# Optimization experiments

Hardware: AMD Instinct MI355X
Metric: run time of the kernel (lower is better)

Reference implementation:

```python
import jax, jax.numpy as jnp
from jax import lax

D_MODEL = 2048
BATCH = 8
SEQ = 2048
DEPTH = 2
DEC_BATCH = 128
DEC_SEQ = 4
PAST_LEN = 8192

N_A_LAYERS = DEPTH // 2
N_B_LAYERS = DEPTH - N_A_LAYERS
N_META = 16
A_HEADS = 4
A_DV = D_MODEL // A_HEADS
A_DK = A_DV // 2
A_CHUNK = 128
A_GATE_CAP = 15.0
A_IN_COLS = 2 * A_HEADS * A_DK + 2 * A_HEADS * A_DV + 2 * A_HEADS
B_HEADS = 32
B_DH = D_MODEL // B_HEADS
B_KV_HEADS = 4
B_GROUP = B_HEADS // B_KV_HEADS
WINDOW = 128
B_BLOCK = 128
D_FF = ((8 * D_MODEL // 3 + 255) // 256) * 256
EPS = 1e-6


def rms_norm(x, g):
    xf = x.astype(jnp.float32)
    y = xf * lax.rsqrt(jnp.mean(xf * xf, axis=-1, keepdims=True) + EPS)
    return (y * g.astype(jnp.float32)).astype(x.dtype)


def swiglu_ffn(x, w_in, w_out):
    g, u = jnp.split(x @ w_in, 2, axis=-1)
    return (jax.nn.silu(g) * u) @ w_out


def alibi_slopes():
    h = jnp.arange(1, B_HEADS + 1, dtype=jnp.float32)
    return jnp.exp2(-8.0 * h / B_HEADS).reshape(B_KV_HEADS, B_GROUP)


def mlstm_project(xn, w_in, b_gate):
    bsz, t = xn.shape[0], xn.shape[1]
    p = xn @ w_in
    qk = A_HEADS * A_DK
    hv = A_HEADS * A_DV
    cuts = [qk, 2 * qk, 2 * qk + hv, 2 * qk + 2 * hv, 2 * qk + 2 * hv + A_HEADS]
    q, k, v, o, ig, fg = jnp.split(p, cuts, axis=-1)
    q = q.reshape(bsz, t, A_HEADS, A_DK)
    k = k.reshape(bsz, t, A_HEADS, A_DK) * (A_DK ** -0.5)
    v = v.reshape(bsz, t, A_HEADS, A_DV)
    gates = jnp.concatenate([ig, fg], axis=-1).astype(jnp.float32) + b_gate.astype(jnp.float32)
    gates = A_GATE_CAP * jnp.tanh(gates / A_GATE_CAP)
    ig, fg = jnp.split(gates, 2, axis=-1)
    return q, k, v, o, ig, jax.nn.log_sigmoid(fg)


def mlstm_chunk(carry, inp):
    c_prev, n_prev, m_prev = carry
    q, k, v, ig, log_f = inp
    q = q.astype(jnp.float32)
    k = k.astype(jnp.float32)
    v = v.astype(jnp.float32)
    L = q.shape[1]
    b = jnp.cumsum(log_f, axis=1).transpose(0, 2, 1)
    igt = ig.transpose(0, 2, 1)
    causal = jnp.tril(jnp.ones((L, L), dtype=bool))
    d_log = jnp.where(causal, b[..., :, None] - b[..., None, :] + igt[..., None, :], -jnp.inf)
    inter_log = b + m_prev[..., None]
    m_t = jnp.maximum(inter_log, jnp.max(d_log, axis=-1))
    w_intra = jnp.exp(d_log - m_t[..., None])
    w_inter = jnp.exp(inter_log - m_t)
    s = jnp.einsum('blhd,bshd->bhls', q, k) * w_intra
    num = jnp.einsum('bhls,bshv->bhlv', s, v) + w_inter[..., None] * jnp.einsum('blhd,bhdv->bhlv', q, c_prev)
    den = jnp.sum(s, axis=-1) + w_inter * jnp.einsum('blhd,bhd->bhl', q, n_prev)
    den = jnp.maximum(jnp.abs(den), jnp.exp(-m_t))
    h = (num / den[..., None]).transpose(0, 2, 1, 3)
    b_last = b[..., -1]
    w_log = b_last[..., None] - b + igt
    m_new = jnp.maximum(b_last + m_prev, jnp.max(w_log, axis=-1))
    w_state = jnp.exp(w_log - m_new[..., None])
    decay = jnp.exp(b_last + m_prev - m_new)
    c_new = decay[..., None, None] * c_prev + jnp.einsum('bhs,bshd,bshv->bhdv', w_state, k, v)
    n_new = decay[..., None] * n_prev + jnp.einsum('bhs,bshd->bhd', w_state, k)
    return (c_new, n_new, m_new), h


def mlstm_prompt(q, k, v, ig, log_f):
    bsz = q.shape[0]
    zero = (jnp.zeros((bsz, A_HEADS, A_DK, A_DV), jnp.float32),
            jnp.zeros((bsz, A_HEADS, A_DK), jnp.float32),
            jnp.zeros((bsz, A_HEADS), jnp.float32))
    arrs = (q, k, v, ig, log_f)
    carry, h_meta = mlstm_chunk(zero, tuple(a[:, :N_META] for a in arrs))

    def to_chunks(a):
        r = a[:, N_META:]
        nc = r.shape[1] // A_CHUNK
        return jnp.moveaxis(r.reshape((bsz, nc, A_CHUNK) + r.shape[2:]), 1, 0)

    carry, h_seq = lax.scan(mlstm_chunk, carry, tuple(to_chunks(a) for a in arrs))
    h_seq = jnp.moveaxis(h_seq, 0, 1).reshape(bsz, -1, A_HEADS, A_DV)
    return jnp.concatenate([h_meta, h_seq], axis=1), carry


def mlstm_out(h, o, head_gain, w_out, dtype):
    hn = h * lax.rsqrt(jnp.mean(h * h, axis=-1, keepdims=True) + EPS)
    hn = hn.reshape(h.shape[0], h.shape[1], A_HEADS * A_DV) * head_gain.astype(jnp.float32)
    return (hn * jax.nn.sigmoid(o.astype(jnp.float32))).astype(dtype) @ w_out


def shared_kv(h, kv_norm, w_kv, k_norm):
    xn = rms_norm(h, kv_norm)
    kv = (xn @ w_kv).reshape(h.shape[0], h.shape[1], 2, B_KV_HEADS, B_DH)
    return rms_norm(kv[:, :, 0], k_norm), kv[:, :, 1]


def b_queries(xn, w_q, q_norm):
    q = (xn @ w_q).reshape(xn.shape[0], xn.shape[1], B_KV_HEADS, B_GROUP, B_DH)
    return rms_norm(q, q_norm)


def sink_attention(q, k, v, valid, dist, sinks):
    slopes = alibi_slopes()
    s = jnp.einsum('bnqgrd,bnkgd->bngrqk', q, k).astype(jnp.float32) * (B_DH ** -0.5)
    s = s - slopes[None, None, :, :, None, None] * dist[None, :, None, None]
    s = jnp.where(valid[None, :, None, None], s, -jnp.inf)
    sink = sinks.astype(jnp.float32)[None, None, :, :, None]
    mx = jnp.maximum(jnp.max(s, axis=-1), sink)
    p = jnp.exp(s - mx[..., None])
    den = jnp.sum(p, axis=-1) + jnp.exp(sink - mx)
    return jnp.einsum('bngrqk,bnkgd->bnqgrd', p / den[..., None], v.astype(jnp.float32))


def window_attn_prompt(q, k, v, sinks):
    bsz, t = q.shape[0], q.shape[1]
    nb = -(-t // B_BLOCK)
    pad = nb * B_BLOCK - t
    qb = jnp.pad(q, ((0, 0), (0, pad), (0, 0), (0, 0), (0, 0))).reshape(bsz, nb, B_BLOCK, B_KV_HEADS, B_GROUP, B_DH)
    kp = jnp.pad(k, ((0, 0), (B_BLOCK, pad), (0, 0), (0, 0))).reshape(bsz, nb + 1, B_BLOCK, B_KV_HEADS, B_DH)
    vp = jnp.pad(v, ((0, 0), (B_BLOCK, pad), (0, 0), (0, 0))).reshape(bsz, nb + 1, B_BLOCK, B_KV_HEADS, B_DH)
    meta_shape = (bsz, nb, N_META, B_KV_HEADS, B_DH)
    keys = jnp.concatenate([jnp.broadcast_to(k[:, None, :N_META], meta_shape), kp[:, :-1], kp[:, 1:]], axis=2)
    vals = jnp.concatenate([jnp.broadcast_to(v[:, None, :N_META], meta_shape), vp[:, :-1], vp[:, 1:]], axis=2)
    blk = jnp.arange(nb)[:, None]
    t_pos = blk * B_BLOCK + jnp.arange(B_BLOCK)[None, :]
    s_band = (blk - 1) * B_BLOCK + jnp.arange(2 * B_BLOCK)[None, :]
    s_meta = jnp.broadcast_to(jnp.arange(N_META)[None, :], (nb, N_META))
    s_all = jnp.concatenate([s_meta, s_band], axis=1)
    is_meta = jnp.concatenate([jnp.ones((N_META,), bool), jnp.zeros((2 * B_BLOCK,), bool)])
    rel = t_pos[:, :, None] - s_all[:, None, :]
    band_ok = (rel >= 0) & (rel < WINDOW) & (s_all[:, None, :] >= 0) & (s_all[:, None, :] < t)
    valid = jnp.where(is_meta[None, None, :], rel >= WINDOW, band_ok)
    dist = jnp.minimum(rel, WINDOW).astype(jnp.float32)
    o = sink_attention(qb, keys, vals, valid, dist, sinks)
    return o.reshape(bsz, nb * B_BLOCK, B_HEADS * B_DH)[:, :t]


def window_attn_sample(q, k_new, v_new, k_meta, v_meta, k_win, v_win, sinks):
    bsz, s_len = q.shape[0], q.shape[1]
    keys = jnp.concatenate([k_meta, k_win, k_new.astype(k_win.dtype)], axis=1)[:, None]
    vals = jnp.concatenate([v_meta, v_win, v_new.astype(v_win.dtype)], axis=1)[:, None]
    t_pos = PAST_LEN + jnp.arange(s_len)
    s_all = jnp.concatenate([jnp.arange(N_META), PAST_LEN - WINDOW + jnp.arange(WINDOW), PAST_LEN + jnp.arange(s_len)])
    is_meta = jnp.concatenate([jnp.ones((N_META,), bool), jnp.zeros((WINDOW + s_len,), bool)])
    rel = t_pos[:, None] - s_all[None, :]
    valid = jnp.where(is_meta[None, :], rel >= WINDOW, (rel >= 0) & (rel < WINDOW))
    dist = jnp.minimum(rel, WINDOW).astype(jnp.float32)
    o = sink_attention(q[:, None], keys, vals, valid[None], dist[None], sinks)
    return o.reshape(bsz, s_len, B_HEADS * B_DH)


def trunk(h, a_mixer, make_kv, b_mixer, ffn_norm, w_ffn_in, w_ffn_out, mix_norm):
    a_states = []
    kv = None
    for layer in range(DEPTH):
        if layer == N_A_LAYERS:
            kv = make_kv(h)
        h = h + 0.5 * swiglu_ffn(rms_norm(h, ffn_norm[layer, 0]), w_ffn_in[layer, 0], w_ffn_out[layer, 0])
        xn = rms_norm(h, mix_norm[layer])
        if layer < N_A_LAYERS:
            out, st = a_mixer(layer, xn)
            a_states.append(st)
        else:
            out = b_mixer(layer - N_A_LAYERS, xn, kv)
        h = h + out
        h = h + 0.5 * swiglu_ffn(rms_norm(h, ffn_norm[layer, 1]), w_ffn_in[layer, 1], w_ffn_out[layer, 1])
    return h, a_states, kv


def setup_inputs(seed: int = 0) -> dict:
    key = jax.random.key(seed)
    ks = jax.random.split(key, 32)

    def nrm(k, shape, scale):
        return jax.random.normal(k, shape, jnp.float32) * scale

    f_bias = jnp.linspace(3.0, 6.0, A_HEADS, dtype=jnp.float32)[None, :] + nrm(ks[20], (N_A_LAYERS, A_HEADS), 0.1)
    i_bias = nrm(ks[21], (N_A_LAYERS, A_HEADS), 0.1)
    return {
        'x_prompt': nrm(ks[0], (BATCH, SEQ, D_MODEL), 1.0),
        'x_sample': nrm(ks[1], (DEC_BATCH, DEC_SEQ, D_MODEL), 1.0),
        'state_C': nrm(ks[2], (N_A_LAYERS, DEC_BATCH, A_HEADS, A_DK, A_DV), 0.1),
        'state_n': nrm(ks[3], (N_A_LAYERS, DEC_BATCH, A_HEADS, A_DK), 0.1),
        'state_m': nrm(ks[4], (N_A_LAYERS, DEC_BATCH, A_HEADS), 1.0),
        'cache_k_meta': nrm(ks[5], (DEC_BATCH, N_META, B_KV_HEADS, B_DH), 1.0),
        'cache_v_meta': nrm(ks[6], (DEC_BATCH, N_META, B_KV_HEADS, B_DH), 1.0),
        'cache_k_win': nrm(ks[7], (DEC_BATCH, WINDOW, B_KV_HEADS, B_DH), 1.0),
        'cache_v_win': nrm(ks[8], (DEC_BATCH, WINDOW, B_KV_HEADS, B_DH), 1.0),
        'meta_tokens': nrm(ks[9], (N_META, D_MODEL), 1.0),
        'ffn_norm': 1.0 + nrm(ks[10], (DEPTH, 2, D_MODEL), 0.02),
        'w_ffn_in': nrm(ks[11], (DEPTH, 2, D_MODEL, 2 * D_FF), D_MODEL ** -0.5),
        'w_ffn_out': nrm(ks[12], (DEPTH, 2, D_FF, D_MODEL), D_FF ** -0.5),
        'mix_norm': 1.0 + nrm(ks[13], (DEPTH, D_MODEL), 0.02),
        'w_a_in': nrm(ks[14], (N_A_LAYERS, D_MODEL, A_IN_COLS), D_MODEL ** -0.5),
        'b_a_gate': jnp.concatenate([i_bias, f_bias], axis=-1),
        'a_head_norm': 1.0 + nrm(ks[15], (N_A_LAYERS, A_HEADS * A_DV), 0.02),
        'w_a_out': nrm(ks[16], (N_A_LAYERS, A_HEADS * A_DV, D_MODEL), (A_HEADS * A_DV) ** -0.5),
        'kv_norm': 1.0 + nrm(ks[17], (D_MODEL,), 0.02),
        'w_kv': nrm(ks[18], (D_MODEL, 2 * B_KV_HEADS * B_DH), D_MODEL ** -0.5),
        'k_norm': 1.0 + nrm(ks[19], (B_DH,), 0.02),
        'w_q': nrm(ks[22], (N_B_LAYERS, D_MODEL, B_HEADS * B_DH), D_MODEL ** -0.5),
        'q_norm': 1.0 + nrm(ks[23], (N_B_LAYERS, B_DH), 0.02),
        'sinks': nrm(ks[24], (N_B_LAYERS, B_HEADS), 0.5),
# ... rest of the reference not shown
```

## Files before the change

kernel.hip:

```cpp
#include <hip/hip_runtime.h>
#include <cstdio>
#include <cstdint>
namespace pg8 {
#define PG8_LAS __attribute__((address_space(3)))
typedef unsigned short bf16_t;
typedef short bf16x8 __attribute__((ext_vector_type(8)));
typedef float f32x4 __attribute__((ext_vector_type(4)));
typedef unsigned u32x4 __attribute__((ext_vector_type(4)));
constexpr int BM = 256, BK = 64, HALF = 128, HTB = HALF * BK * 2  , STAGE_BYTES = 8 * HTB, NXCD = 8, WGM = 8;

__host__ __device__ __forceinline__ int lds_byte(int r, int c) { const int st = (r >> 4) * 2 + (c >> 5), rr = r & 15, cc = c & 31, ob = rr * 64 + cc * 2; return st * 1024 + (ob ^ (((ob >> 9) & 1) << 5)); }
__host__ __device__ __forceinline__ void stage_rc(int b, int& R, int& C) { const int st = b / 1024, sb = b % 1024, swz = sb ^ (((sb >> 9) & 1) << 5); R = (st >> 1) * 16 + swz / 64; C = (st & 1) * 32 + (swz % 64) / 2; }
__host__ __device__ __forceinline__ int perm32(int rho) { const int n = rho >> 4, i = rho & 15; return 8 * (i >> 2) + 4 * n + (i & 3); }

struct Unit { int pm, pn; };
struct Gemm { const bf16_t* A; const bf16_t* Bt; int M, N, K; };

struct StaticOrder {
    int nM, nN, nwg, G, c;
    __host__ __device__ void init(int M, int N, int G_, int c_) { nM = M / BM; nN = N / BM; nwg = nM * nN; G = G_; c = c_; }
    __host__ __device__ bool next(int i, Unit& u) const {
        const long L = (long)i * G + c; if (L >= nwg) return false;
        int wgid = (int)L; { const int q = nwg / NXCD, r = nwg % NXCD, xcd = wgid % NXCD, off = wgid / NXCD; wgid = (xcd < r ? xcd * (q + 1) : r * (q + 1) + (xcd - r) * q) + off; }
        const int nig = WGM * nN, gid = wgid / nig, fm = gid * WGM, gsz = (nM - fm) < WGM ? (nM - fm) : WGM;
// ... 532 lines not shown
            const bf16* vp = QKVO + (rowbase + 2 * lane) * NAIN + 2048 + h * ADV + 64 * j + 8 * wave;
            const v4u r0 = *(const v4u*)vp, r1 = *(const v4u*)(vp + NAIN);
#pragma unroll
            for (int e = 0; e < 8; ++e) *(LAS unsigned*)(lds + ML_VT + (8 * wave + e) * ML_VTS + 4 * lane) = bfel(r0, e) | (bfel(r1, e) << 16);
        }
        ML_LOAD_K(0);
        __syncthreads();
        const float decay = ga[640];
        f32x4 aqc[5], as_[8];
#pragma unroll
        for (int vb = 0; vb < 5; ++vb) { aqc[vb] = (f32x4){0.f, 0.f, 0.f, 0.f};
#pragma unroll
            for (int ks = 0; ks < 8; ++ks) { const bf16x8 bfr = *(const LAS bf16x8*)(lds + ML_CTB + (16 * vb + i16) * ML_CTBS + (32 * ks + 8 * g) * 2); aqc[vb] = MFMA16(qf[ks], bfr, aqc[vb]); } }
#pragma unroll
        for (int jb = 0; jb < 8; ++jb) as_[jb] = (f32x4){0.f, 0.f, 0.f, 0.f};
        ML_HALF(0);
        __syncthreads();
        ML_PUT_CTB(0);
        ML_LOAD_K(1);
        __syncthreads();
        ML_HALF(1);
        ML_PUT_CTB(1);
        const int tl = 16 * wave + i16; const float pmt = ga[128 + tl];
        bf16x8 pf[4];
#pragma unroll
        for (int kk = 0; kk < 4; ++kk) { float pv[8];
#pragma unroll
            for (int hb = 0; hb < 2; ++hb) { const int jb = 2 * kk + hb; const f32x4 av = *(const LAS f32x4*)(ga + 16 * jb + 4 * g);
#pragma unroll
                for (int r = 0; r < 4; ++r) { const int s = 16 * jb + 4 * g + r; const float wgt = (s <= tl) ? __expf(av[r] - pmt) : 0.f; pv[4 * hb + r] = as_[jb][r] * wgt; } }
            v4u w; w.x = pk2(pv[0], pv[1]); w.y = pk2(pv[2], pv[3]); w.z = pk2(pv[4], pv[5]); w.w = pk2(pv[6], pv[7]); pf[kk] = __builtin_bit_cast(bf16x8, w); }
        f32x4 apv[5];
#pragma unroll
        for (int vb = 0; vb < 5; ++vb) { apv[vb] = (f32x4){0.f, 0.f, 0.f, 0.f};
#pragma unroll
            for (int kk = 0; kk < 4; ++kk) { const LAS unsigned char* vp = lds + ML_VT + (16 * vb + i16) * ML_VTS + (32 * kk + 4 * g) * 2;
                const v2u lo = *(const LAS v2u*)vp, hi = *(const LAS v2u*)(vp + 32); const v4u w = (v4u){lo.x, lo.y, hi.x, hi.y};
                apv[vb] = MFMA16(pf[kk], __builtin_bit_cast(bf16x8, w), apv[vb]); } }
        const f32x4 wi4 = *(const LAS f32x4*)(ga + 256 + 16 * wave + 4 * g), ef4 = *(const LAS f32x4*)(ga + 384 + 16 * wave + 4 * g);
#pragma unroll
        for (int r = 0; r < 4; ++r) { const int tr = 16 * wave + 4 * g + r; const float wi = wi4[r];
            float den = apv[4][r] + wi * aqc[4][r]; den = __shfl(den, lane & 48); den = fmaxf(fabsf(den), ef4[r]);
            const float inv = 1.0f / den; float ss = 0.f; const bool ok = tr < nvalid;
#pragma unroll
            for (int vb = 0; vb < 4; ++vb) { const float hv = (apv[vb][r] + wi * aqc[vb][r]) * inv; ss += hv * hv;
                if (ok) HM[(rowbase + tr) * DM + h * ADV + 64 * j + 16 * vb + i16] = hv; }
            ss += __shfl_xor(ss, 1); ss += __shfl_xor(ss, 2); ss += __shfl_xor(ss, 4); ss += __shfl_xor(ss, 8);
            if (ok && i16 == 0) HSSQ[(rowbase + tr) * 32 + h * 8 + j] = ss; }
    }
    const size_t bh = (size_t)b * AH + h;
#pragma unroll
    for (int dh = 0; dh < 2; ++dh) { const int d = 128 * dh + 16 * wave + i16;
#pragma unroll
        for (int vb = 0; vb < 4; ++vb) *(f32x4*)(out + O_CP + (bh * ADK + d) * ADV + 64 * j + 16 * vb + 4 * g) = accC[dh][vb];
        if (j == 0 && g == 0) out[O_NP + bh * ADK + d] = accC[dh][4][0]; }
    if (j == 0 && tid == 0) out[O_MP + bh] = m_prev;
}

__device__ __forceinline__ void mlstm_sample_unit(LAS unsigned char* lds, const bf16* QKVO, const float* GATES, const float* stC, const float* stN, const float* stM,
                                                  float* HM, float* HSSQ, float* out, int b, int h, int tid, int wave, int lane) {
    LAS float* qT = (LAS float*)lds;
    LAS float* wkT = (LAS float*)(lds + 4096);
    LAS float* qN = (LAS float*)(lds + 8192);
    LAS float* kN = (LAS float*)(lds + 12288);
    LAS float* dots = (LAS float*)(lds + 16384);
    LAS float* red = (LAS float*)(lds + 16640);
    const int row0 = MPR + DECS * b; const size_t bh = (size_t)b * AH + h;
    float ig[4], bb[4], a_[4], pm[4], wint[4], efl[4], wst[4];
    const float mprev = stM[bh];
    { float run = 0.f, pmax = -INFINITY;
#pragma unroll
      for (int s = 0; s < 4; ++s) { ig[s] = GATES[(size_t)(row0 + s) * 8 + h]; run += GATES[(size_t)(row0 + s) * 8 + 4 + h]; bb[s] = run; a_[s] = ig[s] - bb[s]; pmax = fmaxf(pmax, a_[s]);
          pm[s] = fmaxf(mprev, pmax); wint[s] = __expf(mprev - pm[s]); efl[s] = __expf(-(bb[s] + pm[s])); } }
    const float Mx = pm[3], decay = __expf(mprev - Mx), mnew = bb[3] + Mx;
#pragma unroll
    for (int s = 0; s < 4; ++s) wst[s] = __expf(a_[s] - Mx);
    __syncthreads();
    { const int s = tid >> 7, d2 = (tid & 127) * 2; const bf16* qp = QKVO + (size_t)(row0 + s) * NAIN + h * ADK + d2;
      const unsigned qq = *(const unsigned*)qp, kk = *(const unsigned*)(qp + 1024);
      const float q0 = bflo(qq), q1 = bfhi(qq), k0 = bflo(kk), k1 = bfhi(kk);
      const float w = s == 0 ? wst[0] : s == 1 ? wst[1] : s == 2 ? wst[2] : wst[3];
      qT[d2 * 4 + s] = q0; qT[(d2 + 1) * 4 + s] = q1; wkT[d2 * 4 + s] = w * k0; wkT[(d2 + 1) * 4 + s] = w * k1;
      qN[s * 256 + d2] = q0; qN[s * 256 + d2 + 1] = q1; kN[s * 256 + d2] = k0; kN[s * 256 + d2 + 1] = k1; }
    __syncthreads();
    for (int x = wave; x < 20; x += 8) { float p = 0.f;
        if (x < 16) { const int t = x >> 2, s = x & 3;
#pragma unroll
            for (int i = 0; i < 4; ++i) p += qN[t * 256 + lane + 64 * i] * kN[s * 256 + lane + 64 * i]; }
        else { const int t = x - 16;
#pragma unroll
            for (int i = 0; i < 4; ++i) p += qN[t * 256 + lane + 64 * i] * stN[bh * ADK + lane + 64 * i]; }
        p = wave_sum(p); if (lane == 0) dots[x] = p; }
    __syncthreads();
    float P[4][4], deninv[4];
#pragma unroll
    for (int t = 0; t < 4; ++t) { float den = 0.f;
#pragma unroll
        for (int s = 0; s < 4; ++s) { P[t][s] = s <= t ? dots[4 * t + s] * __expf(a_[s] - pm[t]) : 0.f; den += P[t][s]; }
        den += wint[t] * dots[16 + t]; deninv[t] = 1.0f / fmaxf(fabsf(den), efl[t]); }
    const int eq = tid & 127, dq = tid >> 7;
    f32x4 vv[4];
#pragma unroll
    for (int s = 0; s < 4; ++s) { const v2u w = *(const v2u*)(QKVO + (size_t)(row0 + s) * NAIN + 2048 + h * ADV + 4 * eq); vv[s] = (f32x4){bflo(w.x), bfhi(w.x), bflo(w.y), bfhi(w.y)}; }
    f32x4 qc[4];
#pragma unroll
    for (int t = 0; t < 4; ++t) qc[t] = (f32x4){0.f, 0.f, 0.f, 0.f};
    const float* Cin = stC + bh * ADK * ADV + 4 * eq; float* Cout = out + O_CS + bh * ADK * ADV + 4 * eq;
#pragma unroll 8
    for (int dd = 0; dd < 64; ++dd) { const int d = 64 * dq + dd;
        const f32x4 c = *(const f32x4*)(Cin + (size_t)d * ADV); const f32x4 q4 = *(const LAS f32x4*)(qT + 4 * d), k4 = *(const LAS f32x4*)(wkT + 4 * d);
#pragma unroll
        for (int t = 0; t < 4; ++t) qc[t] += c * q4[t];
        *(f32x4*)(Cout + (size_t)d * ADV) = c * decay + vv[0] * k4[0] + vv[1] * k4[1] + vv[2] * k4[2] + vv[3] * k4[3]; }
#pragma unroll
    for (int t = 0; t < 4; ++t) *(LAS f32x4*)(red + (dq * 4 + t) * 512 + 4 * eq) = qc[t];
    __syncthreads();
    { const int e = tid; float ve[4];
#pragma unroll
      for (int s = 0; s < 4; ++s) ve[s] = __uint_as_float((unsigned)QKVO[(size_t)(row0 + s) * NAIN + 2048 + h * ADV + e] << 16);
#pragma unroll
      for (int t = 0; t < 4; ++t) { const float qcs = (red[(0 * 4 + t) * 512 + e] + red[(1 * 4 + t) * 512 + e]) + (red[(2 * 4 + t) * 512 + e] + red[(3 * 4 + t) * 512 + e]);
          float pvv = 0.f;
#pragma unroll
          for (int s = 0; s < 4; ++s) pvv += P[t][s] * ve[s];
          const float hv = (pvv + wint[t] * qcs) * deninv[t];
          HM[(size_t)(row0 + t) * DM + h * ADV + e] = hv;
          const float ss = wave_sum(hv * hv); if (lane == 0) HSSQ[(size_t)(row0 + t) * 32 + h * 8 + wave] = ss; } }
    if (tid < ADK) { const f32x4 k4 = *(const LAS f32x4*)(wkT + 4 * tid); out[O_NS + bh * ADK + tid] = decay * stN[bh * ADK + tid] + ((k4[0] + k4[1]) + (k4[2] + k4[3])); }
    if (tid == 0) out[O_MS + bh] = mnew;
}

__device__ __forceinline__ void mlstm_gate_rows(const float* HM, const float* HSSQ, const bf16* QKVO, const float* gain, bf16* AM, int gw, int NGW, int lane) {
    for (int row = gw; row < MREAL; row += NGW) {
#pragma unroll
        for (int i = 0; i < 4; ++i) {
            const f32x4 s0 = *(const f32x4*)(HSSQ + (size_t)row * 32 + 8 * i), s1 = *(const f32x4*)(HSSQ + (size_t)row * 32 + 8 * i + 4);
            const float rs = rsqrtf((((s0[0] + s0[1]) + (s0[2] + s0[3])) + ((s1[0] + s1[1]) + (s1[2] + s1[3]))) * (1.0f / ADV) + EPS);
            const int c = 512 * i + 8 * lane;
            const f32x4 h0 = *(const f32x4*)(HM + (size_t)row * DM + c), h1 = *(const f32x4*)(HM + (size_t)row * DM + c + 4);
            const f32x4 g0 = *(const f32x4*)(gain + c), g1 = *(const f32x4*)(gain + c + 4);
            const v4u ow = *(const v4u*)(QKVO + (size_t)row * NAIN + 4096 + c);
            float o[8];
#pragma unroll
            for (int e = 0; e < 8; ++e) { const float ov = __uint_as_float(bfel(ow, e) << 16); const float sg = __builtin_amdgcn_rcpf(1.0f + __expf(-ov));
                const float hv = e < 4 ? h0[e & 3] * g0[e & 3] : h1[e & 3] * g1[e & 3]; o[e] = hv * rs * sg; }
            v4u w; w.x = pk2(o[0], o[1]); w.y = pk2(o[2], o[3]); w.z = pk2(o[4], o[5]); w.w = pk2(o[6], o[7]);
            *(v4u*)(AM + (size_t)row * DM + c) = w;
        }
    }
}

template <int NKEY> struct AttnLds { static constexpr int KNS = 144, KN = 0, VT = NKEY * 144, VTS = NKEY * 2 + 16, END = VT + 64 * VTS; };

template <int NKEY, class MaskF>
__device__ __forceinline__ void attn_tblock(LAS unsigned char* lds, const bf16* qlane  , float slope, float sink, const MaskF& mask,
                                            bf16* orow  , int nq_valid, int lane) {
    typedef AttnLds<NKEY> L; constexpr int NJB = NKEY / 16;
    const int i16 = lane & 15, g = lane >> 4;
    bf16x8 qf[2];
    qf[0] = *(const bf16x8*)qlane; qf[1] = *(const bf16x8*)(qlane + 32);
    f32x4 sacc[NJB];
#pragma unroll
    for (int jb = 0; jb < NJB; ++jb) { sacc[jb] = (f32x4){0.f, 0.f, 0.f, 0.f};
#pragma unroll
        for (int ks = 0; ks < 2; ++ks) { const bf16x8 af = *(const LAS bf16x8*)(lds + L::KN + (16 * jb + i16) * L::KNS + (32 * ks + 8 * g) * 2); sacc[jb] = MFMA16(af, qf[ks], sacc[jb]); } }
    float mx = sink;
#pragma unroll
    for (int jb = 0; jb < NJB; ++jb)
#pragma unroll
        for (int r = 0; r < 4; ++r) { float dist; const bool ok = mask(16 * jb + 4 * g + r, i16, dist); const float sv = ok ? sacc[jb][r] - slope * dist : -INFINITY; sacc[jb][r] = sv; mx = fmaxf(mx, sv); }
    mx = fmaxf(mx, __shfl_xor(mx, 16)); mx = fmaxf(mx, __shfl_xor(mx, 32));
    float sum = 0.f;
#pragma unroll
    for (int jb = 0; jb < NJB; ++jb)
#pragma unroll
        for (int r = 0; r < 4; ++r) { const float p = __expf(sacc[jb][r] - mx); sacc[jb][r] = p; sum += p; }
    sum += __shfl_xor(sum, 16); sum += __shfl_xor(sum, 32);
    sum += __expf(sink - mx);
    const float inv = 1.0f / sum;
    f32x4 oacc[4];
#pragma unroll
    for (int db = 0; db < 4; ++db) oacc[db] = (f32x4){0.f, 0.f, 0.f, 0.f};
#pragma unroll
    for (int kk = 0; kk < NJB / 2; ++kk) {
        v4u w; w.x = pk2(sacc[2 * kk][0], sacc[2 * kk][1]); w.y = pk2(sacc[2 * kk][2], sacc[2 * kk][3]); w.z = pk2(sacc[2 * kk + 1][0], sacc[2 * kk + 1][1]); w.w = pk2(sacc[2 * kk + 1][2], sacc[2 * kk + 1][3]);
        const bf16x8 pf = __builtin_bit_cast(bf16x8, w);
#pragma unroll
        for (int db = 0; db < 4; ++db) { const LAS unsigned char* vp = lds + L::VT + (16 * db + i16) * L::VTS + (32 * kk + 4 * g) * 2;
            const v2u lo = *(const LAS v2u*)vp, hi = *(const LAS v2u*)(vp + 32); const v4u bw = (v4u){lo.x, lo.y, hi.x, hi.y};
            oacc[db] = MFMA16(pf, __builtin_bit_cast(bf16x8, bw), oacc[db]); } }
#pragma unroll
    for (int r = 0; r < 4; ++r) { const float ir = __shfl(inv, 4 * g + r);
        if (4 * g + r < nq_valid) {
#pragma unroll
            for (int db = 0; db < 4; ++db) orow[(size_t)(4 * g + r) * DM + 16 * db + i16] = (bf16)(pk2(oacc[db][r] * ir, 0.f) & 0xffffu); } }
}

struct MaskPrompt { int tpos0  , band0  ;
    __device__ __forceinline__ bool operator()(int kk, int tq, float& dist) const {
        const int tpos = tpos0 + tq;
        if (kk < NMETA) { dist = (float)WIN; return tpos - kk >= WIN; }
        const int pos = band0 + kk - NMETA, rel = tpos - pos; dist = (float)rel;
        return kk < NMETA + 256 && rel >= 0 && rel < WIN && pos >= 0 && pos < TP; } };
struct MaskSample {
    __device__ __forceinline__ bool operator()(int kk, int tq, float& dist) const {
        if (kk < NMETA) { dist = (float)WIN; return true; }
        if (kk < NMETA + WIN) { const int rel = WIN + tq - (kk - NMETA); dist = (float)rel; return rel >= 0 && rel < WIN; }
        const int rel = tq - (kk - NMETA - WIN); dist = (float)rel; return kk < NMETA + WIN + DECS && rel >= 0; } };

__device__ __forceinline__ void attn_prompt_unit(LAS unsigned char* lds, const bf16* QB, const bf16* KB, const bf16* VB, const float* sinks, bf16* AM, int b, int g, int n, int tid, int wave, int lane) {
    typedef AttnLds<288> L;
    __syncthreads();
    for (int it = tid; it < 288 * 8; it += 512) { const int kk = it >> 3, ch = it & 7;
        const int pos = kk < NMETA ? kk : 128 * (n - 1) + kk - NMETA; v4u r = (v4u){0u, 0u, 0u, 0u};
        if (kk < NMETA + 256 && pos >= 0 && pos < TP) r = *(const v4u*)(KB + ((size_t)b * TP + pos) * 256 + g * 64 + 8 * ch);
        *(LAS v4u*)(lds + L::KN + kk * L::KNS + 16 * ch) = r; }
    for (int it = tid; it < 144 * 8; it += 512) { const int ch = it / 144, p = it - ch * 144; v4u r0 = (v4u){0u, 0u, 0u, 0u}, r1 = r0;
        { const int kk = 2 * p, pos = kk < NMETA ? kk : 128 * (n - 1) + kk - NMETA; if (kk < NMETA + 256 && pos >= 0 && pos < TP) r0 = *(const v4u*)(VB + ((size_t)b * TP + pos) * 256 + g * 64 + 8 * ch); }
        { const int kk = 2 * p + 1, pos = kk < NMETA ? kk : 128 * (n - 1) + kk - NMETA; if (kk < NMETA + 256 && pos >= 0 && pos < TP) r1 = *(const v4u*)(VB + ((size_t)b * TP + pos) * 256 + g * 64 + 8 * ch); }
#pragma unroll
        for (int e = 0; e < 8; ++e) *(LAS unsigned*)(lds + L::VT + (8 * ch + e) * L::VTS + 4 * p) = bfel(r0, e) | (bfel(r1, e) << 16); }
    __syncthreads();
    const int hh = 8 * g + wave; const float slope = exp2f(-0.25f * (float)(hh + 1)), sink = sinks[hh];
    for (int tb = 0; tb < 8; ++tb) { const int tpos0 = 128 * n + 16 * tb; if (tpos0 >= TP) break;
        const size_t row0 = (size_t)b * TP + tpos0;
        MaskPrompt mk{tpos0, 128 * (n - 1)};
        attn_tblock<288>(lds, QB + (row0 + (lane & 15)) * DM + hh * 64 + 8 * (lane >> 4), slope, sink, mk, AM + row0 * DM + hh * 64, 16, lane); }
}
__device__ __forceinline__ void attn_sample_unit(LAS unsigned char* lds, const bf16* QB, const bf16* KB, const bf16* VB, const float* ckm, const float* cvm, const float* ckw, const float* cvw,
                                                 const float* sinks, bf16* AM, int b, int g, int tid, int wave, int lane) {
    typedef AttnLds<160> L;
    __syncthreads();
    for (int it = tid; it < 160 * 8; it += 512) { const int kk = it >> 3, ch = it & 7; v4u r = (v4u){0u, 0u, 0u, 0u};
        if (kk < NMETA + WIN) { const float* src = kk < NMETA ? ckm + (((size_t)b * NMETA + kk) * BKV + g) * 64 + 8 * ch : ckw + (((size_t)b * WIN + (kk - NMETA)) * BKV + g) * 64 + 8 * ch;
            const f32x4 f0 = *(const f32x4*)src, f1 = *(const f32x4*)(src + 4); r.x = pk2(f0[0], f0[1]); r.y = pk2(f0[2], f0[3]); r.z = pk2(f1[0], f1[1]); r.w = pk2(f1[2], f1[3]); }
        else if (kk < NMETA + WIN + DECS) r = *(const v4u*)(KB + ((size_t)MPR + DECS * b + (kk - NMETA - WIN)) * 256 + g * 64 + 8 * ch);
        *(LAS v4u*)(lds + L::KN + kk * L::KNS + 16 * ch) = r; }
    for (int it = tid; it < 80 * 8; it += 512) { const int ch = it / 80, p = it - ch * 80; v4u rr[2];
#pragma unroll
        for (int q = 0; q < 2; ++q) { const int kk = 2 * p + q; v4u r = (v4u){0u, 0u, 0u, 0u};
            if (kk < NMETA + WIN) { const float* src = kk < NMETA ? cvm + (((size_t)b * NMETA + kk) * BKV + g) * 64 + 8 * ch : cvw + (((size_t)b * WIN + (kk - NMETA)) * BKV + g) * 64 + 8 * ch;
                const f32x4 f0 = *(const f32x4*)src, f1 = *(const f32x4*)(src + 4); r.x = pk2(f0[0], f0[1]); r.y = pk2(f0[2], f0[3]); r.z = pk2(f1[0], f1[1]); r.w = pk2(f1[2], f1[3]); }
            else if (kk < NMETA + WIN + DECS) r = *(const v4u*)(VB + ((size_t)MPR + DECS * b + (kk - NMETA - WIN)) * 256 + g * 64 + 8 * ch);
            rr[q] = r; }
#pragma unroll
        for (int e = 0; e < 8; ++e) *(LAS unsigned*)(lds + L::VT + (8 * ch + e) * L::VTS + 4 * p) = bfel(rr[0], e) | (bfel(rr[1], e) << 16); }
    __syncthreads();
    const int hh = 8 * g + wave; const float slope = exp2f(-0.25f * (float)(hh + 1)), sink = sinks[hh];
    const size_t row0 = (size_t)MPR + DECS * b;
    MaskSample mk;
    attn_tblock<160>(lds, QB + (row0 + (lane & 15)) * DM + hh * 64 + 8 * (lane >> 4), slope, sink, mk, AM + row0 * DM + hh * 64, DECS, lane);
}
__device__ __forceinline__ void kv_outputs(const Args& a, const bf16* KB, const bf16* VB, size_t gtid, size_t gthreads) {
    float* out = a.out;
    for (size_t i = gtid; i < (size_t)NBATCH * (NMETA + WIN) * 256; i += gthreads) { const int c = (int)(i & 255); const int rr = (int)(i >> 8); const int b = rr / (NMETA + WIN), q = rr - b * (NMETA + WIN);
        const int t = q < NMETA ? q : TP - WIN + (q - NMETA); const size_t src = ((size_t)b * TP + t) * 256 + c;
        const float kv = __uint_as_float((unsigned)KB[src] << 16), vv = __uint_as_float((unsigned)VB[src] << 16);
        if (q < NMETA) { out[O_KMP + ((size_t)b * NMETA + q) * 256 + c] = kv; out[O_VMP + ((size_t)b * NMETA + q) * 256 + c] = vv; }
        else { out[O_KWP + ((size_t)b * WIN + (q - NMETA)) * 256 + c] = kv; out[O_VWP + ((size_t)b * WIN + (q - NMETA)) * 256 + c] = vv; } }
    for (size_t i = gtid; i < (size_t)DECB * WIN * 64; i += gthreads) { const int c4 = (int)(i & 63) * 4; const int rr = (int)(i >> 6); const int b = rr >> 7, jj = rr & 127;
        f32x4 kv, vv;
        if (jj < WIN - DECS) { kv = *(const f32x4*)(a.in[I_CKW] + ((size_t)b * WIN + jj + DECS) * 256 + c4); vv = *(const f32x4*)(a.in[I_CVW] + ((size_t)b * WIN + jj + DECS) * 256 + c4); }
        else { const size_t src = ((size_t)MPR + DECS * b + (jj - (WIN - DECS))) * 256 + c4; const v2u kw = *(const v2u*)(KB + src), vw = *(const v2u*)(VB + src);
            kv = (f32x4){bflo(kw.x), bfhi(kw.x), bflo(kw.y), bfhi(kw.y)}; vv = (f32x4){bflo(vw.x), bfhi(vw.x), bflo(vw.y), bfhi(vw.y)}; }
        *(f32x4*)(out + O_KWS + ((size_t)b * WIN + jj) * 256 + c4) = kv; *(f32x4*)(out + O_VWS + ((size_t)b * WIN + jj) * 256 + c4) = vv; }
}

#define GEMM_PHASE(EPI_T, E, Aptr, Bptr, N_, K_) do { pg8::Gemm gg{(const pg8::bf16_t*)(Aptr), (const pg8::bf16_t*)(Bptr), MP, (N_), (K_)}; int bx_ = (int)blockIdx.x; asm volatile("" : "+s"(bx_)); pg8::StaticOrder SS; SS.init(MP, (N_), G, bx_); \
    pg8::gemm_phase<EPI_T, pg8::StaticOrder, true, true>(lds, gg, SS, (E)); } while (0)

__global__ void __launch_bounds__(NWAVES * 64, 2) yoco_fwd(Args args) {
    extern __shared__ __attribute__((aligned(16))) unsigned char lds_raw[];
    LAS unsigned char* lds = (LAS unsigned char*)lds_raw;
    volatile LAS unsigned* MISC = (volatile LAS unsigned*)(lds + MISC_OFF);
    const int tid = threadIdx.x, lane = tid & 63, wave = __builtin_amdgcn_readfirstlane(tid >> 6);
    const int G = gridDim.x, gw = blockIdx.x * NWAVES + wave, NGW = G * NWAVES;
    unsigned char* ws = args.ws;
    for (int u = tid; u < (LDS_BYTES - MISC_OFF) / 4; u += NWAVES * 64) ((LAS unsigned*)(lds + MISC_OFF))[u] = 0u;
    __syncthreads();
    XcdBarrier bar = xcd_barrier_post((unsigned*)(ws + WS_CTL) + CW_BAR, MISC + 8);

    float* H = (float*)(ws + WS_H); bf16* AB = (bf16*)(ws + WS_AB); bf16* ACT = (bf16*)(ws + WS_ACT); bf16* QKVO = (bf16*)(ws + WS_ACT);
    float* HM = (float*)(ws + WS_HM); bf16* AM = (bf16*)(ws + WS_AM); bf16* QB = (bf16*)(ws + WS_QB); bf16* KB = (bf16*)(ws + WS_KB); bf16* VB = (bf16*)(ws + WS_VB);
    float* SSQ = (float*)(ws + WS_SSQ); float* HSSQ = (float*)(ws + WS_HSSQ); float* GATES = (float*)(ws + WS_GATES);

    p0_prologue(args, lds, gw, NGW, wave, lane);
    xcd_barrier(bar);

    { EpiSwiglu E{ACT, SSQ}; GEMM_PHASE(EpiSwiglu, E, AB, ws + WS_W1 + 0 * SZ_W1, 2 * DFF, DM); }
    xcd_barrier(bar);
    { EpiResid<false> E{H, AB, SSQ, 0.5f, nullptr}; GEMM_PHASE(EpiResid<false>, E, ACT, ws + WS_W2 + 0 * SZ_W2, DM, DFF); }
    xcd_barrier(bar);

    { EpiQkvo E{QKVO, SSQ, GATES, args.in[I_BAG]}; GEMM_PHASE(EpiQkvo, E, AB, ws + WS_WAIN, NAIN_PAD, DM); }
    xcd_barrier(bar);
    for (int u = blockIdx.x; u < NBATCH * AH * 8; u += G) mlstm_prompt_unit(lds, QKVO, GATES, HM, HSSQ, args.out, u >> 5, (u >> 3) & 3, u & 7, tid, wave, lane);
    for (int u = blockIdx.x; u < DECB * AH; u += G) mlstm_sample_unit(lds, QKVO, GATES, args.in[I_SC], args.in[I_SN], args.in[I_SM], HM, HSSQ, args.out, u >> 2, u & 3, tid, wave, lane);
    xcd_barrier(bar);
    mlstm_gate_rows(HM, HSSQ, QKVO, args.in[I_AHN], AM, gw, NGW, lane);
    xcd_barrier(bar);
    { EpiResid<false> E{H, AB, SSQ, 1.0f, nullptr}; GEMM_PHASE(EpiResid<false>, E, AM, ws + WS_WAOUT, DM, DM); }
    xcd_barrier(bar);

    { EpiSwiglu E{ACT, SSQ}; GEMM_PHASE(EpiSwiglu, E, AB, ws + WS_W1 + 1 * SZ_W1, 2 * DFF, DM); }
    xcd_barrier(bar);
    { EpiResid<false> E{H, AB, SSQ, 0.5f, nullptr}; GEMM_PHASE(EpiResid<false>, E, ACT, ws + WS_W2 + 1 * SZ_W2, DM, DFF); }
    xcd_barrier(bar);

    { EpiHead E{KB, 256, VB, 256, 1, SSQ, args.in[I_KN], 1.0f}; GEMM_PHASE(EpiHead, E, AB, ws + WS_WKV, 512, DM); }
    { EpiSwiglu E{ACT, SSQ}; GEMM_PHASE(EpiSwiglu, E, AB, ws + WS_W1 + 2 * SZ_W1, 2 * DFF, DM); }
    xcd_barrier(bar);
    { EpiResid<false> E{H, AB, SSQ, 0.5f, nullptr}; GEMM_PHASE(EpiResid<false>, E, ACT, ws + WS_W2 + 2 * SZ_W2, DM, DFF); }
    xcd_barrier(bar);

    { EpiHead E{QB, DM, QB, DM, 8, SSQ, args.in[I_QN], 0.125f}; GEMM_PHASE(EpiHead, E, AB, ws + WS_WQ, DM, DM); }
    xcd_barrier(bar);
    kv_outputs(args, KB, VB, (size_t)blockIdx.x * (NWAVES * 64) + tid, (size_t)G * NWAVES * 64);
    for (int u = blockIdx.x; u < NBATCH * BKV * 17; u += G) { const int n = u % 17, bg = u / 17; attn_prompt_unit(lds, QB, KB, VB, args.in[I_SINK], AM, bg >> 2, bg & 3, n, tid, wave, lane); }
    for (int u = blockIdx.x; u < DECB * BKV; u += G) attn_sample_unit(lds, QB, KB, VB, args.in[I_CKM], args.in[I_CVM], args.in[I_CKW], args.in[I_CVW], args.in[I_SINK], AM, u >> 2, u & 3, tid, wave, lane);
    xcd_barrier(bar);
    { EpiResid<false> E{H, AB, SSQ, 1.0f, nullptr}; GEMM_PHASE(EpiResid<false>, E, AM, ws + WS_WBO, DM, DM); }
    xcd_barrier(bar);

    { EpiSwiglu E{ACT, SSQ}; GEMM_PHASE(EpiSwiglu, E, AB, ws + WS_W1 + 3 * SZ_W1, 2 * DFF, DM); }
    xcd_barrier(bar);
    { EpiResid<true> E{H, AB, SSQ, 0.5f, args.out}; GEMM_PHASE(EpiResid<true>, E, ACT, ws + WS_W2 + 3 * SZ_W2, DM, DFF); }
}

extern "C" void kernel_launch(void* const* d_in, const int* in_sizes, int n_in, void* d_out, int out_size, void* d_ws, size_t ws_size, hipStream_t stream) {
    static int grid = 0;
    if (grid == 0) {
        if (n_in != 25 || (size_t)out_size != O_END || ws_size < WS_END) { fprintf(stderr, "kernel_launch: unexpected shapes (n_in %d, out %d vs %zu, ws %zu vs %zu); nothing launched\n", n_in, out_size, (size_t)O_END, ws_size, (size_t)WS_END); grid = -1; return; }
        int dev = 0, cus = 0, per_cu = 0;
        if (hipGetDevice(&dev) != hipSuccess || hipDeviceGetAttribute(&cus, hipDeviceAttributeMultiprocessorCount, dev) != hipSuccess) { grid = -1; return; }
        if (hipFuncSetAttribute((const void*)yoco_fwd, hipFuncAttributeMaxDynamicSharedMemorySize, LDS_BYTES) != hipSuccess) { fprintf(stderr, "kernel_launch: hipFuncSetAttribute failed\n"); grid = -1; return; }
        if (hipOccupancyMaxActiveBlocksPerMultiprocessor(&per_cu, (const void*)yoco_fwd, NWAVES * 64, LDS_BYTES) != hipSuccess || per_cu < 1) fprintf(stderr, "kernel_launch: occupancy query says %d\n", per_cu);
        (void)hipGetLastError();
        grid = cus;
    }
    if (grid < 0) return;
    (void)in_sizes;
    if (hipMemsetAsync((char*)d_ws + WS_CTL, 0, CTL_ZERO_BYTES, stream) != hipSuccess) return;
    Args a{};
    for (int i = 0; i < 25; ++i) a.in[i] = (const float*)d_in[i];
    a.out = (float*)d_out; a.ws = (unsigned char*)d_ws;
    hipLaunchKernelGGL(yoco_fwd, dim3(grid), dim3(NWAVES * 64), LDS_BYTES, stream, a);
}
```

Measured before the change: 6.488 ms.

## Skip masked key blocks in windowed attention and prefetch Q fragments

The attention tile routine now visits only 10 key blocks per query tile (the meta block plus the band of blocks overlapping the window) through a block-index mapping, where before it swept all 288 or 160 keys. The mask becomes one precomputed relative-offset check per lane. Q fragments are loaded before the LDS fill, and the next tile's Q is prefetched during the loop. K/V global loads are batched into registers before the LDS stores, and the output PV MFMA is transposed so each lane writes packed 4-element vectors. Together these cut MFMA and exp work on masked positions and raise memory-level parallelism, at the cost of more registers and tricky index arithmetic.

```diff
diff --git a/kernel.hip b/kernel.hip
--- a/kernel.hip
+++ b/kernel.hip
@@ -708,23 +708,25 @@
 
 template <int NKEY> struct AttnLds { static constexpr int KNS = 144, KN = 0, VT = NKEY * 144, VTS = NKEY * 2 + 16, END = VT + 64 * VTS; };
 
-template <int NKEY, class MaskF>
-__device__ __forceinline__ void attn_tblock(LAS unsigned char* lds, const bf16* qlane  , float slope, float sink, const MaskF& mask,
+struct AttnMask { int rel0, lim, mrel;
+    __device__ __forceinline__ bool operator()(int jj, int blk, int r, float& dist) const {
+        if (jj == 0) { dist = (float)WIN; return mrel - r >= WIN; }
+        const int rel = rel0 - 16 * blk - r; dist = (float)rel; return (unsigned)rel <= (unsigned)lim; } };
+template <int NKEY, int NJB, class BlkF>
+__device__ __forceinline__ void attn_tblock(LAS unsigned char* lds, const bf16x8 qf0, const bf16x8 qf1, float slope, float sink, const AttnMask& mask, const BlkF& blk,
                                             bf16* orow  , int nq_valid, int lane) {
-    typedef AttnLds<NKEY> L; constexpr int NJB = NKEY / 16;
+    typedef AttnLds<NKEY> L;
     const int i16 = lane & 15, g = lane >> 4;
-    bf16x8 qf[2];
-    qf[0] = *(const bf16x8*)qlane; qf[1] = *(const bf16x8*)(qlane + 32);
     f32x4 sacc[NJB];
 #pragma unroll
     for (int jb = 0; jb < NJB; ++jb) { sacc[jb] = (f32x4){0.f, 0.f, 0.f, 0.f};
-#pragma unroll
-        for (int ks = 0; ks < 2; ++ks) { const bf16x8 af = *(const LAS bf16x8*)(lds + L::KN + (16 * jb + i16) * L::KNS + (32 * ks + 8 * g) * 2); sacc[jb] = MFMA16(af, qf[ks], sacc[jb]); } }
+        const LAS unsigned char* kp = lds + L::KN + (16 * blk(jb) + i16) * L::KNS + 16 * g;
+        sacc[jb] = MFMA16(*(const LAS bf16x8*)kp, qf0, sacc[jb]); sacc[jb] = MFMA16(*(const LAS bf16x8*)(kp + 64), qf1, sacc[jb]); }
     float mx = sink;
 #pragma unroll
     for (int jb = 0; jb < NJB; ++jb)
 #pragma unroll
-        for (int r = 0; r < 4; ++r) { float dist; const bool ok = mask(16 * jb + 4 * g + r, i16, dist); const float sv = ok ? sacc[jb][r] - slope * dist : -INFINITY; sacc[jb][r] = sv; mx = fmaxf(mx, sv); }
+        for (int r = 0; r < 4; ++r) { float dist; const bool ok = mask(jb, blk(jb), r, dist); const float sv = ok ? sacc[jb][r] - slope * dist : -INFINITY; sacc[jb][r] = sv; mx = fmaxf(mx, sv); }
     mx = fmaxf(mx, __shfl_xor(mx, 16)); mx = fmaxf(mx, __shfl_xor(mx, 32));
     float sum = 0.f;
 #pragma unroll
@@ -742,50 +744,55 @@
         v4u w; w.x = pk2(sacc[2 * kk][0], sacc[2 * kk][1]); w.y = pk2(sacc[2 * kk][2], sacc[2 * kk][3]); w.z = pk2(sacc[2 * kk + 1][0], sacc[2 * kk + 1][1]); w.w = pk2(sacc[2 * kk + 1][2], sacc[2 * kk + 1][3]);
         const bf16x8 pf = __builtin_bit_cast(bf16x8, w);
 #pragma unroll
-        for (int db = 0; db < 4; ++db) { const LAS unsigned char* vp = lds + L::VT + (16 * db + i16) * L::VTS + (32 * kk + 4 * g) * 2;
-            const v2u lo = *(const LAS v2u*)vp, hi = *(const LAS v2u*)(vp + 32); const v4u bw = (v4u){lo.x, lo.y, hi.x, hi.y};
-            oacc[db] = MFMA16(pf, __builtin_bit_cast(bf16x8, bw), oacc[db]); } }
-#pragma unroll
-    for (int r = 0; r < 4; ++r) { const float ir = __shfl(inv, 4 * g + r);
-        if (4 * g + r < nq_valid) {
-#pragma unroll
-            for (int db = 0; db < 4; ++db) orow[(size_t)(4 * g + r) * DM + 16 * db + i16] = (bf16)(pk2(oacc[db][r] * ir, 0.f) & 0xffffu); } }
-}
-
-struct MaskPrompt { int tpos0  , band0  ;
-    __device__ __forceinline__ bool operator()(int kk, int tq, float& dist) const {
-        const int tpos = tpos0 + tq;
-        if (kk < NMETA) { dist = (float)WIN; return tpos - kk >= WIN; }
-        const int pos = band0 + kk - NMETA, rel = tpos - pos; dist = (float)rel;
-        return kk < NMETA + 256 && rel >= 0 && rel < WIN && pos >= 0 && pos < TP; } };
-struct MaskSample {
-    __device__ __forceinline__ bool operator()(int kk, int tq, float& dist) const {
-        if (kk < NMETA) { dist = (float)WIN; return true; }
-        if (kk < NMETA + WIN) { const int rel = WIN + tq - (kk - NMETA); dist = (float)rel; return rel >= 0 && rel < WIN; }
-        const int rel = tq - (kk - NMETA - WIN); dist = (float)rel; return kk < NMETA + WIN + DECS && rel >= 0; } };
+        for (int db = 0; db < 4; ++db) { const LAS unsigned char* vp = lds + L::VT + (16 * db + i16) * L::VTS + 8 * g;
+            const v2u lo = *(const LAS v2u*)(vp + 32 * blk(2 * kk)), hi = *(const LAS v2u*)(vp + 32 * blk(2 * kk + 1)); const v4u bw = (v4u){lo.x, lo.y, hi.x, hi.y};
+            oacc[db] = MFMA16(__builtin_bit_cast(bf16x8, bw), pf, oacc[db]); } }
+    if (i16 < nq_valid) {
+#pragma unroll
+        for (int db = 0; db < 4; ++db) { const f32x4 o = oacc[db] * inv; v2u w; w.x = pk2(o[0], o[1]); w.y = pk2(o[2], o[3]); *(v2u*)(orow + (size_t)i16 * DM + 16 * db + 4 * g) = w; } }
+}
 
 __device__ __forceinline__ void attn_prompt_unit(LAS unsigned char* lds, const bf16* QB, const bf16* KB, const bf16* VB, const float* sinks, bf16* AM, int b, int g, int n, int tid, int wave, int lane) {
     typedef AttnLds<288> L;
-    __syncthreads();
-    for (int it = tid; it < 288 * 8; it += 512) { const int kk = it >> 3, ch = it & 7;
-        const int pos = kk < NMETA ? kk : 128 * (n - 1) + kk - NMETA; v4u r = (v4u){0u, 0u, 0u, 0u};
-        if (kk < NMETA + 256 && pos >= 0 && pos < TP) r = *(const v4u*)(KB + ((size_t)b * TP + pos) * 256 + g * 64 + 8 * ch);
-        *(LAS v4u*)(lds + L::KN + kk * L::KNS + 16 * ch) = r; }
-    for (int it = tid; it < 144 * 8; it += 512) { const int ch = it / 144, p = it - ch * 144; v4u r0 = (v4u){0u, 0u, 0u, 0u}, r1 = r0;
-        { const int kk = 2 * p, pos = kk < NMETA ? kk : 128 * (n - 1) + kk - NMETA; if (kk < NMETA + 256 && pos >= 0 && pos < TP) r0 = *(const v4u*)(VB + ((size_t)b * TP + pos) * 256 + g * 64 + 8 * ch); }
-        { const int kk = 2 * p + 1, pos = kk < NMETA ? kk : 128 * (n - 1) + kk - NMETA; if (kk < NMETA + 256 && pos >= 0 && pos < TP) r1 = *(const v4u*)(VB + ((size_t)b * TP + pos) * 256 + g * 64 + 8 * ch); }
-#pragma unroll
-        for (int e = 0; e < 8; ++e) *(LAS unsigned*)(lds + L::VT + (8 * ch + e) * L::VTS + 4 * p) = bfel(r0, e) | (bfel(r1, e) << 16); }
-    __syncthreads();
     const int hh = 8 * g + wave; const float slope = exp2f(-0.25f * (float)(hh + 1)), sink = sinks[hh];
+    const bf16* qbase = QB + ((size_t)b * TP + 128 * n + (lane & 15)) * DM + hh * 64 + 8 * (lane >> 4);
+    bf16x8 q0 = *(const bf16x8*)qbase, q1 = *(const bf16x8*)(qbase + 32);
+    __syncthreads();
+    { v4u kr[5], vr0[3], vr1[3];
+#pragma unroll
+      for (int i = 0; i < 5; ++i) { const int it = tid + 512 * i, kk = it >> 3, ch = it & 7; const int pos = kk < NMETA ? kk : 128 * (n - 1) + kk - NMETA; kr[i] = (v4u){0u, 0u, 0u, 0u};
+          if (it < 288 * 8 && kk < NMETA + 256 && pos >= 0 && pos < TP) kr[i] = *(const v4u*)(KB + ((size_t)b * TP + pos) * 256 + g * 64 + 8 * ch); }
+#pragma unroll
+      for (int i = 0; i < 3; ++i) { const int it = tid + 512 * i, ch = it / 144, p = it - ch * 144; vr0[i] = (v4u){0u, 0u, 0u, 0u}; vr1[i] = vr0[i];
+          if (it < 144 * 8) {
+              { const int kk = 2 * p, pos = kk < NMETA ? kk : 128 * (n - 1) + kk - NMETA; if (kk < NMETA + 256 && pos >= 0 && pos < TP) vr0[i] = *(const v4u*)(VB + ((size_t)b * TP + pos) * 256 + g * 64 + 8 * ch); }
+              { const int kk = 2 * p + 1, pos = kk < NMETA ? kk : 128 * (n - 1) + kk - NMETA; if (kk < NMETA + 256 && pos >= 0 && pos < TP) vr1[i] = *(const v4u*)(VB + ((size_t)b * TP + pos) * 256 + g * 64 + 8 * ch); } } }
+#pragma unroll
+      for (int i = 0; i < 5; ++i) { const int it = tid + 512 * i, kk = it >> 3, ch = it & 7; if (it < 288 * 8) *(LAS v4u*)(lds + L::KN + kk * L::KNS + 16 * ch) = kr[i]; }
+#pragma unroll
+      for (int i = 0; i < 3; ++i) { const int it = tid + 512 * i, ch = it / 144, p = it - ch * 144;
+          if (it < 144 * 8) {
+#pragma unroll
+              for (int e = 0; e < 8; ++e) *(LAS unsigned*)(lds + L::VT + (8 * ch + e) * L::VTS + 4 * p) = bfel(vr0[i], e) | (bfel(vr1[i], e) << 16); } } }
+    __syncthreads();
     for (int tb = 0; tb < 8; ++tb) { const int tpos0 = 128 * n + 16 * tb; if (tpos0 >= TP) break;
         const size_t row0 = (size_t)b * TP + tpos0;
-        MaskPrompt mk{tpos0, 128 * (n - 1)};
-        attn_tblock<288>(lds, QB + (row0 + (lane & 15)) * DM + hh * 64 + 8 * (lane >> 4), slope, sink, mk, AM + row0 * DM + hh * 64, 16, lane); }
+        const int tbn = (tb < 7 && tpos0 + 16 < TP) ? tb + 1 : tb;
+        const bf16x8 n0 = *(const bf16x8*)(qbase + (size_t)tbn * 16 * DM), n1 = *(const bf16x8*)(qbase + (size_t)tbn * 16 * DM + 32);
+        __builtin_amdgcn_sched_barrier(0);
+        const int tpos = tpos0 + (lane & 15);
+        const AttnMask mk{tpos - 128 * (n - 1) + NMETA - 4 * (lane >> 4), tpos < WIN - 1 ? tpos : WIN - 1, tpos - 4 * (lane >> 4)};
+        const auto blk = [tb](int jj) { return jj == 0 ? 0 : tb + jj; };
+        attn_tblock<288, 10>(lds, q0, q1, slope, sink, mk, blk, AM + row0 * DM + hh * 64, 16, lane);
+        q0 = n0; q1 = n1; }
 }
 __device__ __forceinline__ void attn_sample_unit(LAS unsigned char* lds, const bf16* QB, const bf16* KB, const bf16* VB, const float* ckm, const float* cvm, const float* ckw, const float* cvw,
                                                  const float* sinks, bf16* AM, int b, int g, int tid, int wave, int lane) {
     typedef AttnLds<160> L;
+    const int hh = 8 * g + wave; const float slope = exp2f(-0.25f * (float)(hh + 1)), sink = sinks[hh];
+    const size_t row0 = (size_t)MPR + DECS * b;
+    const bf16* qbase = QB + (row0 + (lane & 15)) * DM + hh * 64 + 8 * (lane >> 4);
+    const bf16x8 q0 = *(const bf16x8*)qbase, q1 = *(const bf16x8*)(qbase + 32);
     __syncthreads();
     for (int it = tid; it < 160 * 8; it += 512) { const int kk = it >> 3, ch = it & 7; v4u r = (v4u){0u, 0u, 0u, 0u};
         if (kk < NMETA + WIN) { const float* src = kk < NMETA ? ckm + (((size_t)b * NMETA + kk) * BKV + g) * 64 + 8 * ch : ckw + (((size_t)b * WIN + (kk - NMETA)) * BKV + g) * 64 + 8 * ch;
@@ -802,10 +809,9 @@
 #pragma unroll
         for (int e = 0; e < 8; ++e) *(LAS unsigned*)(lds + L::VT + (8 * ch + e) * L::VTS + 4 * p) = bfel(rr[0], e) | (bfel(rr[1], e) << 16); }
     __syncthreads();
-    const int hh = 8 * g + wave; const float slope = exp2f(-0.25f * (float)(hh + 1)), sink = sinks[hh];
-    const size_t row0 = (size_t)MPR + DECS * b;
-    MaskSample mk;
-    attn_tblock<160>(lds, QB + (row0 + (lane & 15)) * DM + hh * 64 + 8 * (lane >> 4), slope, sink, mk, AM + row0 * DM + hh * 64, DECS, lane);
+    const AttnMask mk{WIN + (lane & 15) + NMETA - 4 * (lane >> 4), WIN - 1, 1 << 20};
+    const auto blk = [](int jj) { return jj; };
+    attn_tblock<160, 10>(lds, q0, q1, slope, sink, mk, blk, AM + row0 * DM + hh * 64, DECS, lane);
 }
 __device__ __forceinline__ void kv_outputs(const Args& a, const bf16* KB, const bf16* VB, size_t gtid, size_t gthreads) {
     float* out = a.out;
```

New measurement: 6.398 ms. About the same (-1.4%).
